# Performance work log

Hardware: AMD Instinct MI355X
Metric: run time of the kernel (lower is better)

Reference implementation:

```python
import jax, jax.numpy as jnp
from jax import lax

D_MODEL = 2048
BATCH = 2
SEQ = 4096
DEC_BATCH = 8
DEC_SEQ = 1
PAST_LEN = 16384

HEAD_DIM = 64
D_RWKV = D_MODEL // 2
D_ATT = D_MODEL - D_RWKV
D_MIX = D_RWKV + D_ATT
N_RWKV_HEADS = D_RWKV // HEAD_DIM
N_ATT_HEADS = D_ATT // HEAD_DIM
LORA_W = 96
LORA_A = 96
SHIFT_W = 3 * D_RWKV + LORA_W + LORA_A
D_IN = SHIFT_W + D_RWKV + 4 * D_ATT
DIL_PATTERNS = ((128, 1), (512, 4), (2048, 16))
WIN_MAX = max(w for w, _ in DIL_PATTERNS)
BLK = 128
RMS_EPS = 1e-6
GN_EPS = 64e-5
L2_EPS = 1e-12


def rms_norm(x, g, eps=RMS_EPS):
    x32 = x.astype(jnp.float32)
    return x32 * lax.rsqrt(jnp.mean(x32 * x32, axis=-1, keepdims=True) + eps) * g.astype(jnp.float32)


def alibi_slopes(n_heads):
    return 2.0 ** (-8.0 * jnp.arange(1, n_heads + 1, dtype=jnp.float32) / n_heads)


def wkv7_scan(S0, r, decay, k, v, a_vec, b_vec):
    def step(S, inp):
        r_t, w_t, k_t, v_t, a_t, b_t = inp
        sa = jnp.einsum('bhij,bhj->bhi', S, a_t)
        S = S * w_t[:, :, None, :] + sa[..., None] * b_t[:, :, None, :] + v_t[..., None] * k_t[:, :, None, :]
        y_t = jnp.einsum('bhij,bhj->bhi', S, r_t)
        return S, y_t
    xs = tuple(jnp.swapaxes(t, 0, 1) for t in (r, decay, k, v, a_vec, b_vec))
    S_T, ys = lax.scan(step, S0, xs)
    return S_T, jnp.swapaxes(ys, 0, 1)


def rwkv7_branch(zs_mix, g_r, S0, w0, w_up, a0, a_up, k_k, k_a, r_k, gn_w, gn_b):
    B, T, _ = zs_mix.shape
    heads = lambda t: t.reshape(B, T, N_RWKV_HEADS, HEAD_DIM)
    r = zs_mix[..., 0:D_RWKV]
    k = zs_mix[..., D_RWKV:2 * D_RWKV]
    v = zs_mix[..., 2 * D_RWKV:3 * D_RWKV]
    wd = zs_mix[..., 3 * D_RWKV:3 * D_RWKV + LORA_W]
    ad = zs_mix[..., 3 * D_RWKV + LORA_W:SHIFT_W]
    w_raw = w0 + jnp.tanh(wd) @ w_up.astype(jnp.float32)
    decay = jnp.exp(-jnp.exp(-jax.nn.softplus(-w_raw) - 0.5))
    a = jax.nn.sigmoid(a0 + ad @ a_up.astype(jnp.float32))
    kk = heads(k * k_k)
    kk = kk / jnp.maximum(jnp.sqrt(jnp.sum(kk * kk, axis=-1, keepdims=True)), L2_EPS)
    k = k * (1.0 + (a - 1.0) * k_a)
    rh, kh, vh, ah = heads(r), heads(k), heads(v), heads(a)
    S_T, y = wkv7_scan(S0, rh, heads(decay), kh, vh, -kk, kk * ah)
    mean = jnp.mean(y, axis=-1, keepdims=True)
    var = jnp.mean(jnp.square(y - mean), axis=-1, keepdims=True)
    y = ((y - mean) * lax.rsqrt(var + GN_EPS)).reshape(B, T, D_RWKV) * gn_w + gn_b
    y = y + (jnp.sum(rh * kh * r_k, axis=-1, keepdims=True) * vh).reshape(B, T, D_RWKV)
    return y * jax.nn.silu(g_r), S_T


def dilated_band_attention(q, k, v, slopes, window, dil):
    B, T, H, D = q.shape
    n_back = window // dil
    L = -(-T // dil)
    nb = -(-L // BLK)
    pad = nb * BLK * dil - T
    blockify = lambda t: jnp.pad(t, ((0, 0), (0, pad), (0, 0), (0, 0))).reshape(B, nb, BLK, dil, H, D)
    with_prev = lambda t: jnp.concatenate(
        [jnp.pad(t, ((0, 0), (1, 0), (0, 0), (0, 0), (0, 0), (0, 0)))[:, :-1], t], axis=2)
    qb = blockify(q)
    kc = with_prev(blockify(k))
    vc = with_prev(blockify(v))
    qi = jnp.arange(BLK)[:, None]
    kj = jnp.arange(2 * BLK)[None, :]
    off = BLK + qi - kj
    valid = ((off >= 0) & (off <= n_back))[None] & ((jnp.arange(nb)[:, None, None] > 0) | (kj[None] >= BLK))
    bias = -slopes[:, None, None] * (off * dil).astype(jnp.float32)[None]
    s = jnp.einsum('bnqrhd,bnkrhd->bnrhqk', qb, kc) + bias[None, None, None]
    s = jnp.where(valid[None, :, None, None], s, -jnp.inf)
    lse = jax.nn.logsumexp(s, axis=-1)
    p = jnp.exp(s - lse[..., None])
    o = jnp.einsum('bnrhqk,bnkrhd->bnqrhd', p, vc).reshape(B, nb * BLK * dil, H, D)[:, :T]
    lse = jnp.transpose(lse, (0, 1, 4, 2, 3)).reshape(B, nb * BLK * dil, H)[:, :T]
    return o, lse


def dilated_gather_attention(q, k_ext, v_ext, slopes, window, dil, buf):
    S = q.shape[1]
    n_keys = window // dil + 1
    offs = jnp.arange(n_keys) * dil
    idx = buf + jnp.arange(S)[:, None] - offs[None, :]
    valid = idx >= 0
    idx = jnp.maximum(idx, 0)
    kg = k_ext[:, idx]
    vg = v_ext[:, idx]
    s = jnp.einsum('bshd,bsjhd->bshj', q, kg) - slopes[None, None, :, None] * offs.astype(jnp.float32)[None, None, None, :]
    s = jnp.where(valid[None, :, None, :], s, -jnp.inf)
    lse = jax.nn.logsumexp(s, axis=-1)
    p = jnp.exp(s - lse[..., None])
    return jnp.einsum('bshj,bsjhd->bshd', p, vg), lse


def mixer_layer(x, shift_prev, S0, k_past, v_past, norm_w, w_in, mu_shift, w0, w_up, a0, a_up,
                k_k, k_a, r_k, gn_w, gn_b, q_norm, k_norm, w_out):
    B, T, _ = x.shape
    xn = rms_norm(x, norm_w).astype(w_in.dtype)
    z = jnp.einsum('btd,de->bte', xn, w_in).astype(jnp.float32)
    zs = z[..., :SHIFT_W]
    zs_prev = jnp.concatenate([shift_prev.astype(jnp.float32)[:, None], zs[:, :-1]], axis=1)
    zs_mix = zs + mu_shift.astype(jnp.float32) * (zs_prev - zs)
    o0 = SHIFT_W
    g_r = z[..., o0:o0 + D_RWKV]
    o0 += D_RWKV
    q = z[..., o0:o0 + D_ATT].reshape(B, T, N_ATT_HEADS, HEAD_DIM)
    ka = z[..., o0 + D_ATT:o0 + 2 * D_ATT].reshape(B, T, N_ATT_HEADS, HEAD_DIM)
    va = z[..., o0 + 2 * D_ATT:o0 + 3 * D_ATT].reshape(B, T, N_ATT_HEADS, HEAD_DIM)
    g_a = z[..., o0 + 3 * D_ATT:o0 + 4 * D_ATT]

    y_r, S_T = rwkv7_branch(zs_mix, g_r, S0, w0, w_up, a0, a_up, k_k, k_a, r_k, gn_w, gn_b)

    qn = rms_norm(q, q_norm) * (HEAD_DIM ** -0.5)
    kn = rms_norm(ka, k_norm)
    slopes = alibi_slopes(N_ATT_HEADS)
    if k_past is None:
        outs = [dilated_band_attention(qn, kn, va, slopes, w, d) for w, d in DIL_PATTERNS]
        keep = min(WIN_MAX, T)
        k_rows, v_rows = kn[:, T - keep:], va[:, T - keep:]
    else:
        buf = k_past.shape[1]
        k_ext = jnp.concatenate([k_past.astype(jnp.float32), kn], axis=1)
        v_ext = jnp.concatenate([v_past.astype(jnp.float32), va], axis=1)
        outs = [dilated_gather_attention(qn, k_ext, v_ext, slopes, w, d, buf) for w, d in DIL_PATTERNS]
        k_rows, v_rows = kn, va
    o_stack = jnp.stack([o for o, _ in outs])
    lse_stack = jnp.stack([l for _, l in outs])
    mix_w = jax.nn.softmax(lse_stack, axis=0)
    o_att = jnp.sum(mix_w[..., None] * o_stack, axis=0).reshape(B, T, D_ATT) * jax.nn.silu(g_a)

    mix = jnp.concatenate([y_r, o_att], axis=-1).astype(w_out.dtype)
    y = x + jnp.einsum('bte,ed->btd', mix, w_out).astype(x.dtype)
    return y, S_T, zs[:, -1], k_rows, v_rows


def setup_inputs(seed: int = 0) -> dict:
    key = jax.random.key(seed)
    ks = jax.random.split(key, 24)
    f32 = jnp.float32
    buf = min(WIN_MAX, PAST_LEN)
    nrm = lambda k, shape, s: s * jax.random.normal(k, shape, f32)
    return {
        'x_prompt': nrm(ks[0], (BATCH, SEQ, D_MODEL), 1.0),
        'x_sample': nrm(ks[1], (DEC_BATCH, DEC_SEQ, D_MODEL), 1.0),
        'state_wkv': nrm(ks[2], (DEC_BATCH, N_RWKV_HEADS, HEAD_DIM, HEAD_DIM), 0.3),
        'state_shift': nrm(ks[3], (DEC_BATCH, SHIFT_W), 1.0),
        'cache_k_win': nrm(ks[4], (DEC_BATCH, buf, N_ATT_HEADS, HEAD_DIM), 1.0),
        'cache_v_win': nrm(ks[5], (DEC_BATCH, buf, N_ATT_HEADS, HEAD_DIM), 1.0),
        'norm_w': 1.0 + nrm(ks[6], (D_MODEL,), 0.05),
        'w_in': nrm(ks[7], (D_MODEL, D_IN), D_MODEL ** -0.5),
        'mu_shift': jax.random.uniform(ks[8], (SHIFT_W,), f32, 0.0, 1.0),
        'w0': jax.random.uniform(ks[9], (D_RWKV,), f32, -2.5, 0.5),
        'w_up': nrm(ks[10], (LORA_W, D_RWKV), 0.5 * LORA_W ** -0.5),
        'a0': nrm(ks[11], (D_RWKV,), 0.5),
        'a_up': nrm(ks[12], (LORA_A, D_RWKV), 0.5 * LORA_A ** -0.5),
        'k_k': 0.85 + nrm(ks[13], (D_RWKV,), 0.05),
        'k_a': 1.0 + nrm(ks[14], (D_RWKV,), 0.05),
        'r_k': nrm(ks[15], (N_RWKV_HEADS, HEAD_DIM), 0.1),
        'gn_w': 1.0 + nrm(ks[16], (D_RWKV,), 0.05),
        'gn_b': nrm(ks[17], (D_RWKV,), 0.05),
        'q_norm': 1.0 + nrm(ks[18], (HEAD_DIM,), 0.05),
        'k_norm': 1.0 + nrm(ks[19], (HEAD_DIM,), 0.05),
        'w_out': nrm(ks[20], (D_MIX, D_MODEL), D_MIX ** -0.5),
    }


def reference(x_prompt, x_sample, state_wkv, state_shift, cache_k_win, cache_v_win,
              norm_w, w_in, mu_shift, w0, w_up, a0, a_up, k_k, k_a, r_k, gn_w, gn_b,
              q_norm, k_norm, w_out):
    weights = (norm_w, w_in, mu_shift, w0, w_up, a0, a_up, k_k, k_a, r_k, gn_w, gn_b, q_norm, k_norm, w_out)
    B = x_prompt.shape[0]
    shift0 = jnp.zeros((B, SHIFT_W), jnp.float32)
    S0 = jnp.zeros((B, N_RWKV_HEADS, HEAD_DIM, HEAD_DIM), jnp.float32)
    y_prompt, wkv_p, shift_p, k_p, v_p = mixer_layer(x_prompt, shift0, S0, None, None, *weights)
    y_sample, wkv_s, shift_s, k_s, v_s = mixer_layer(
        x_sample, state_shift, state_wkv.astype(jnp.float32), cache_k_win, cache_v_win, *weights)
    return (y_prompt, y_sample,
            wkv_p.astype(state_wkv.dtype), shift_p.astype(state_shift.dtype),
            k_p.astype(cache_k_win.dtype), v_p.astype(cache_v_win.dtype),
            wkv_s.astype(state_wkv.dtype), shift_s.astype(state_shift.dtype),
            k_s.astype(cache_k_win.dtype), v_s.astype(cache_v_win.dtype))
```

## Files before the change

### kernel.hip

```cpp
#define PROBE_DUP 0
#include <hip/hip_runtime.h>
#include <hip/hip_cooperative_groups.h>
#include <cstdio>
#include <cstdint>
namespace cg = cooperative_groups;
namespace pg8 {
#define PG8_LAS __attribute__((address_space(3)))
typedef unsigned short bf16_t;
typedef short bf16x8 __attribute__((ext_vector_type(8)));
typedef float f32x4 __attribute__((ext_vector_type(4)));
typedef unsigned u32x4 __attribute__((ext_vector_type(4)));
constexpr int BM = 256, BK = 64, HALF = 128, HTB = HALF * BK * 2, STAGE_BYTES = 8 * HTB, NXCD = 8, WGM = 8;
__host__ __device__ __forceinline__ int lds_byte(int r, int c) { const int st = (r >> 4) * 2 + (c >> 5), rr = r & 15, cc = c & 31, ob = rr * 64 + cc * 2; return st * 1024 + (ob ^ (((ob >> 9) & 1) << 5)); }
__host__ __device__ __forceinline__ void stage_rc(int b, int& R, int& C) { const int st = b / 1024, sb = b % 1024, swz = sb ^ (((sb >> 9) & 1) << 5); R = (st >> 1) * 16 + swz / 64; C = (st & 1) * 32 + (swz % 64) / 2; }
__host__ __device__ __forceinline__ int perm32(int rho) { const int n = rho >> 4, i = rho & 15; return 8 * (i >> 2) + 4 * n + (i & 3); }

struct Unit { int pm, pn; };
struct Gemm { const bf16_t* A; const bf16_t* Bt; int M, N, K; };

struct StaticOrder {
    int nM, nN, nwg, G, c;
    __host__ __device__ void init(int M, int N, int G_, int c_) { nM = M / BM; nN = N / BM; nwg = nM * nN; G = G_; c = c_; }
    __host__ __device__ bool next(int i, Unit& u) const {
        const long L = (long)i * G + c; if (L >= nwg) return false;
// ... 59 lines not shown
    for (;;) {
        const bool has_next = S.next(ui + 1, nxt);
        const char* nA = has_next ? (const char*)g.A + (size_t)nxt.pm * tstep : cA; const char* nB = has_next ? (const char*)g.Bt + (size_t)nxt.pn * tstep : cB;
        for (int t = 0; t < nt; t += 2) {
            const bool last = (t == nt - 2);
            const char* a1 = cA + (size_t)(t + 1) * kstep;
            const char* a2 = last ? nA : cA + (size_t)(t + 2) * kstep; const char* b2 = last ? nB : cB + (size_t)(t + 2) * kstep;
            const char* a3 = a2 + kstep; const char* b3 = b2 + kstep;
            if (last && has_next) S.a_ready(nxt);
            if constexpr (SP2) {
            PG8_LDB(B0, 0, 0); PG8_LDB(B1, 0, 1); PG8_SCHED; PG8_LDA(At, 0, 0); PG8_STAGE(PG8_SA(1, 1), a1 + hstep, voffA);
            PG8_WAIT_V(8); PG8_WAIT_L(0); PG8_BAR; PG8_MMA(0, 0, At, B0); PG8_MMA(0, 1, At, B1); PG8_BAR; PG8_SCHED;
            PG8_LDA(At, 0, 1); PG8_STAGE(PG8_SB(0, 0), b2, voffB); PG8_STAGE(PG8_SB(0, 1), b2 + hstep, voffB); PG8_STAGE(PG8_SA(0, 0), a2, voffA);
            PG8_WAIT_V(8); PG8_WAIT_L(0); PG8_BAR; PG8_MMA(1, 0, At, B0); PG8_MMA(1, 1, At, B1); PG8_BAR; PG8_SCHED;
            PG8_LDB(B0, 1, 0); PG8_LDB(B1, 1, 1); PG8_SCHED; PG8_LDA(At, 1, 0); PG8_STAGE(PG8_SA(0, 1), a2 + hstep, voffA);
            PG8_WAIT_V(8); PG8_WAIT_L(0); PG8_BAR; PG8_MMA(0, 0, At, B0); PG8_MMA(0, 1, At, B1); PG8_BAR; PG8_SCHED;
            PG8_LDA(At, 1, 1); PG8_STAGE(PG8_SB(1, 0), b3, voffB); PG8_STAGE(PG8_SB(1, 1), b3 + hstep, voffB); PG8_STAGE(PG8_SA(1, 0), a3, voffA);
            PG8_WAIT_V(8); PG8_WAIT_L(0); PG8_BAR; PG8_MMA(1, 0, At, B0); PG8_MMA(1, 1, At, B1); PG8_BAR; PG8_SCHED;
            } else {
            PG8_LDB(B0, 0, 0); PG8_SCHED; PG8_LDA(At, 0, 0); PG8_STAGE(PG8_SA(1, 1), a1 + hstep, voffA);
            PG8_WAIT_L(8); PG8_BAR; PG8_WAIT_L(0); PG8_MMA(0, 0, At, B0); PG8_BAR; PG8_SCHED;
            PG8_LDB(B1, 0, 1); PG8_STAGE(PG8_SB(0, 0), b2, voffB);
            PG8_BAR; PG8_WAIT_L(0); PG8_MMA(0, 1, At, B1); PG8_BAR;
            PG8_LDA(At, 0, 1); PG8_STAGE(PG8_SA(0, 0), a2, voffA);
            PG8_BAR; PG8_WAIT_L(0); PG8_MMA(1, 0, At, B0); PG8_BAR; PG8_SCHED;
            PG8_STAGE(PG8_SB(0, 1), b2 + hstep, voffB);
            PG8_WAIT_V(6); PG8_BAR; PG8_MMA(1, 1, At, B1); PG8_BAR;
            PG8_LDB(B0, 1, 0); PG8_SCHED; PG8_LDA(At, 1, 0); PG8_STAGE(PG8_SA(0, 1), a2 + hstep, voffA);
            PG8_WAIT_L(8); PG8_BAR; PG8_WAIT_L(0); PG8_MMA(0, 0, At, B0); PG8_BAR; PG8_SCHED;
            PG8_LDB(B1, 1, 1); PG8_STAGE(PG8_SB(1, 0), b3, voffB);
            PG8_BAR; PG8_WAIT_L(0); PG8_MMA(0, 1, At, B1); PG8_BAR;
            PG8_LDA(At, 1, 1); PG8_STAGE(PG8_SA(1, 0), a3, voffA);
            PG8_BAR; PG8_WAIT_L(0); PG8_MMA(1, 0, At, B0); PG8_BAR; PG8_SCHED;
            PG8_STAGE(PG8_SB(1, 1), b3 + hstep, voffB);
            PG8_WAIT_V(6); PG8_BAR; PG8_MMA(1, 1, At, B1); PG8_BAR;
            }
        }
        if constexpr (ALIGN_EPI) { if (wr == 0) PG8_BAR; }
        if constexpr (!Epi::AFTER_DRAIN) { E(acc, cur, wr, wc, fr, fq); S.done(cur); }
        if (!has_next) break;
#pragma unroll
        for (int a = 0; a < 2; ++a)
#pragma unroll
            for (int b = 0; b < 2; ++b)
#pragma unroll
                for (int m = 0; m < 4; ++m)
#pragma unroll
                    for (int n = 0; n < 2; ++n) acc[a][b][m][n] = (f32x4){0.f, 0.f, 0.f, 0.f};
        cur = nxt; cA = nA; cB = nB; ++ui;
        if constexpr (ALIGN_EPI) { if (wr == 1) PG8_BAR; }
    }
    PG8_WAIT_V(0);
    if constexpr (!ALIGN_EPI) { if (wr == 0) PG8_BAR; }
    PG8_BAR;
    if constexpr (Epi::AFTER_DRAIN) { E.fused(acc, cur, wr, wc, fr, fq, lds, wid, lane); S.done(cur); }
#undef PG8_SA
#undef PG8_SB
#undef PG8_STAGE
#undef PG8_LDA
#undef PG8_LDB
#undef PG8_MMA
#undef PG8_WAIT_V
#undef PG8_WAIT_L
#undef PG8_BAR
#undef PG8_SCHED
}
}
#define GAS __attribute__((address_space(1)))
#define LAS __attribute__((address_space(3)))
typedef unsigned short bf16_t;
typedef short bf16x8 __attribute__((ext_vector_type(8)));
typedef short s16x4 __attribute__((ext_vector_type(4)));
typedef float f32x4 __attribute__((ext_vector_type(4)));
typedef unsigned u32x4 __attribute__((ext_vector_type(4)));
typedef unsigned u32x2 __attribute__((ext_vector_type(2)));
typedef _Float16 h16;
typedef _Float16 h16x4 __attribute__((ext_vector_type(4)));

constexpr int NW = 8, NT = 512;
constexpr int DM = 2048, TSEQ = 4096, MP = 8192, MS = 8, MTOT = 8200, MPAD = 8448;
constexpr int SHW = 3264, NPAD = 8448, DR = 1024;
constexpr size_t MiB = 1u << 20;
constexpr size_t WS_XN = 0, WS_WIN = 33 * MiB, WS_E = 0, WS_WOUT = 97 * MiB, WS_WUP = 105 * MiB, WS_AUP = 105 * MiB + 512 * 1024;
constexpr size_t WS_ZS = 106 * MiB, WS_YR = 106 * MiB, WS_MIX = 159 * MiB, WS_QN = 192 * MiB, WS_KN = WS_QN + 17301504, WS_VA = WS_KN + 17301504, WS_END = 242 * MiB;
constexpr int O_Y = 0, O_YS = 16777216, O_WKVP = 16793600, O_SHP = 16924672, O_KP = 16931200, O_VP = 21125504, O_WKVS = 25319808, O_SHS = 25844096, O_KS = 25870208, O_VS = 25878400;
constexpr int LDS_BYTES = 147456;
constexpr int ESTRIDE = 768;

__device__ __forceinline__ unsigned f2bf(float f) { unsigned u = __builtin_bit_cast(unsigned, f); return (u + 0x7fffu + ((u >> 16) & 1u)) >> 16; }
__device__ __forceinline__ unsigned pk2(float lo, float hi) { return f2bf(lo) | (f2bf(hi) << 16); }
__device__ __forceinline__ float bf2f(unsigned short b) { return __builtin_bit_cast(float, (unsigned)b << 16); }
__device__ __forceinline__ float bflo(unsigned w) { return __builtin_bit_cast(float, w << 16); }
__device__ __forceinline__ float bfhi(unsigned w) { return __builtin_bit_cast(float, w & 0xffff0000u); }
__device__ __forceinline__ float wave_sum(float v) {
#pragma unroll
    for (int o = 1; o < 64; o <<= 1) v += __shfl_xor(v, o);
    return v;
}
__device__ __forceinline__ float wave_max(float v) {
#pragma unroll
    for (int o = 1; o < 64; o <<= 1) v = fmaxf(v, __shfl_xor(v, o));
    return v;
}
__device__ __forceinline__ float silu_f(float x) { return x / (1.f + __expf(-x)); }
__device__ __forceinline__ float sigmoid_f(float x) { return 1.f / (1.f + __expf(-x)); }
#define LDS_WAIT() asm volatile("s_waitcnt lgkmcnt(0)" ::: "memory")

struct EpiIn {
    static constexpr bool PERM = true, AFTER_DRAIN = false;
    bf16_t *zs, *mixg, *qn, *kn, *va; float* out; const float *qnw, *knw;
    __device__ __forceinline__ void shift_out(int row, int col, f32x4 v0, f32x4 v1) const {
        float* dst = nullptr;
        if (row == TSEQ - 1) dst = out + O_SHP + col;
        else if (row == 2 * TSEQ - 1) dst = out + O_SHP + SHW + col;
        else if (row >= MP && row < MTOT) dst = out + O_SHS + (row - MP) * SHW + col;
        if (dst) { *(f32x4*)dst = v0; *(f32x4*)(dst + 4) = v1; }
    }
    __device__ __forceinline__ void operator()(const f32x4 (&acc)[2][2][4][2], const pg8::Unit& u, int wr, int wc, int fr, int fq) const {
        const int pn = u.pn, sec = pn >> 2;
        const int rowb = u.pm * 256 + wr * 64 + fr;
        if (pn == 32) {
#pragma unroll
            for (int ai = 0; ai < 2; ++ai)
#pragma unroll
                for (int m = 0; m < 4; ++m) { const int row = rowb + ai * 128 + m * 16;
#pragma unroll
                    for (int bj = 0; bj < 2; ++bj) { const int p0 = 128 * bj + 32 * wc + 8 * fq;
                        if (p0 < 192) { const f32x4 v0 = acc[ai][bj][m][0], v1 = acc[ai][bj][m][1];
                            u32x4 w; w.x = pk2(v0[0], v0[1]); w.y = pk2(v0[2], v0[3]); w.z = pk2(v1[0], v1[1]); w.w = pk2(v1[2], v1[3]);
                            *(u32x4*)(zs + (size_t)row * SHW + 3072 + p0) = w;
                            shift_out(row, 3072 + p0, v0, v1); } } }
            return;
        }
        const int lcb = (pn & 3) * 256 + wc * 64 + fq * 8;
        if (sec <= 2) {
#pragma unroll
            for (int ai = 0; ai < 2; ++ai)
#pragma unroll
                for (int m = 0; m < 4; ++m) { const int row = rowb + ai * 128 + m * 16;
#pragma unroll
                    for (int bj = 0; bj < 2; ++bj) { const int col = sec * 1024 + lcb + bj * 32; const f32x4 v0 = acc[ai][bj][m][0], v1 = acc[ai][bj][m][1];
                        u32x4 w; w.x = pk2(v0[0], v0[1]); w.y = pk2(v0[2], v0[3]); w.z = pk2(v1[0], v1[1]); w.w = pk2(v1[2], v1[3]);
                        *(u32x4*)(zs + (size_t)row * SHW + col) = w;
                        shift_out(row, col, v0, v1); } }
        } else if (sec == 3 || sec == 7) {
            const int cb = (sec == 7 ? 1024 : 0) + lcb;
#pragma unroll
            for (int ai = 0; ai < 2; ++ai)
#pragma unroll
                for (int m = 0; m < 4; ++m) { const int row = rowb + ai * 128 + m * 16;
#pragma unroll
                    for (int bj = 0; bj < 2; ++bj) { const f32x4 v0 = acc[ai][bj][m][0], v1 = acc[ai][bj][m][1];
                        u32x4 w; w.x = pk2(silu_f(v0[0]), silu_f(v0[1])); w.y = pk2(silu_f(v0[2]), silu_f(v0[3])); w.z = pk2(silu_f(v1[0]), silu_f(v1[1])); w.w = pk2(silu_f(v1[2]), silu_f(v1[3]));
                        *(u32x4*)(mixg + (size_t)row * 2048 + cb + bj * 32) = w; } }
        } else if (sec == 6) {
#pragma unroll
            for (int ai = 0; ai < 2; ++ai)
#pragma unroll
                for (int m = 0; m < 4; ++m) { const int row = rowb + ai * 128 + m * 16;
                    float* dst = nullptr; const int t = row & (TSEQ - 1);
                    if (row < MP) { if (t >= 2048) dst = out + O_VP + ((size_t)((row >> 12) * 2048 + (t - 2048))) * 1024; }
                    else if (row < MTOT) dst = out + O_VS + (size_t)(row - MP) * 1024;
#pragma unroll
                    for (int bj = 0; bj < 2; ++bj) { const int col = lcb + bj * 32; const f32x4 v0 = acc[ai][bj][m][0], v1 = acc[ai][bj][m][1];
                        u32x4 w; w.x = pk2(v0[0], v0[1]); w.y = pk2(v0[2], v0[3]); w.z = pk2(v1[0], v1[1]); w.w = pk2(v1[2], v1[3]);
                        *(u32x4*)(va + (size_t)row * 1024 + col) = w;
                        if (dst) { *(f32x4*)(dst + col) = v0; *(f32x4*)(dst + col + 4) = v1; } } }
// ... 194 lines not shown
#pragma unroll 1
    for (int p = 0; p < 3; ++p) {
        const int d = p == 0 ? 1 : (p == 1 ? 4 : 16);
        const float sd = slope * (float)d;
#pragma unroll 1
        for (int tt = 0; tt < 2; ++tt) {
            const int tile = 2 * wave + tt;
            const int base = p == 0 ? 16 * tile : (p == 1 ? 64 * (tile >> 2) + (tile & 3) : tile);
            const int tok0 = tb + base;
            const bf16_t* qp = qn + (size_t)(mb + tok0 + q * d) * 1024 + h * 64 + 8 * g;
            const bf16x8 qa = *(const bf16x8*)qp, qb = *(const bf16x8*)(qp + 32);
            float m_run = -INFINITY, l_run = 0.f;
            f32x4 O[4];
#pragma unroll
            for (int i = 0; i < 4; ++i) O[i] = (f32x4){0.f, 0.f, 0.f, 0.f};
#pragma unroll 1
            for (int ks = 0; ks < 9; ++ks) {
                int kt = tok0 + (16 * ks + q - 128) * d; kt = kt < 0 ? 0 : kt;
                const bf16_t* kp = kn + (size_t)(mb + kt) * 1024 + h * 64 + 8 * g;
                const bf16x8 ka = *(const bf16x8*)kp, kb = *(const bf16x8*)(kp + 32);
                int vt = tok0 + (16 * ks + (lane >> 2) - 128) * d; vt = vt < 0 ? 0 : vt;
                const bf16_t* vp = va + (size_t)(mb + vt) * 1024 + h * 64 + 16 * (lane & 3);
                const u32x4 v0 = *(const u32x4*)vp, v1 = *(const u32x4*)(vp + 8);
                asm volatile("" ::: "memory");
                *(LAS u32x4*)(vst + (lane >> 2) * 144 + (lane & 3) * 32) = v0; *(LAS u32x4*)(vst + (lane >> 2) * 144 + (lane & 3) * 32 + 16) = v1;
                f32x4 S = (f32x4){0.f, 0.f, 0.f, 0.f};
                S = __builtin_amdgcn_mfma_f32_16x16x32_bf16(ka, qa, S, 0, 0, 0);
                S = __builtin_amdgcn_mfma_f32_16x16x32_bf16(kb, qb, S, 0, 0, 0);
                float s[4]; float mx = -INFINITY;
#pragma unroll
                for (int c = 0; c < 4; ++c) { const int ki = 16 * ks + 4 * g + c; const int off = q + 128 - ki; const int ktok = tok0 + (ki - 128) * d;
                    const bool valid = (off >= 0) && (off <= 128) && (ktok >= 0);
                    s[c] = valid ? S[c] - sd * (float)off : -INFINITY; mx = fmaxf(mx, s[c]); }
                mx = fmaxf(mx, __shfl_xor(mx, 16)); mx = fmaxf(mx, __shfl_xor(mx, 32));
                const float m_new = fmaxf(m_run, mx);
                float sc = 1.f, pe[4] = {0.f, 0.f, 0.f, 0.f};
                if (m_new > -INFINITY) { sc = __expf(m_run - m_new);
#pragma unroll
                    for (int c = 0; c < 4; ++c) pe[c] = __expf(s[c] - m_new); }
                l_run = l_run * sc + ((pe[0] + pe[1]) + (pe[2] + pe[3])); m_run = m_new;
#pragma unroll
                for (int i = 0; i < 4; ++i) O[i] = O[i] * sc;
                u32x2 pw; pw.x = pk2(pe[0], pe[1]); pw.y = pk2(pe[2], pe[3]);
                const s16x4 pb = __builtin_bit_cast(s16x4, pw);
                LDS_WAIT(); asm volatile("" ::: "memory");
#pragma unroll
                for (int blk = 0; blk < 4; ++blk) {
                    const s16x4 vtr = tr_read(vst + (4 * g + ((lane & 15) >> 2)) * 144 + (16 * blk + 4 * (lane & 3)) * 2);
                    O[blk] = __builtin_amdgcn_mfma_f32_16x16x16bf16_1k(vtr, pb, O[blk], 0, 0, 0);
                }
                LDS_WAIT(); asm volatile("" ::: "memory");
            }
            l_run += __shfl_xor(l_run, 16); l_run += __shfl_xor(l_run, 32);
            const int ti = base + q * d;
            LAS float* ar = accL + ti * ACC_PITCH + 4 * g;
            if (p == 0) {
#pragma unroll
                for (int blk = 0; blk < 4; ++blk) *(LAS f32x4*)(ar + 16 * blk) = O[blk];
                if (g == 0) { mL[ti] = m_run; lL[ti] = l_run; }
            } else {
                const float mo = mL[ti], lo = lL[ti];
                const float mn = fmaxf(mo, m_run), ao = __expf(mo - mn), an = __expf(m_run - mn);
#pragma unroll
                for (int blk = 0; blk < 4; ++blk) { const f32x4 old = *(LAS f32x4*)(ar + 16 * blk); *(LAS f32x4*)(ar + 16 * blk) = old * ao + O[blk] * an; }
                LDS_WAIT(); asm volatile("" ::: "memory");
                if (g == 0) { mL[ti] = mn; lL[ti] = lo * ao + l_run * an; }
            }
        }
        __syncthreads();
    }
    {
        const int ti = tid >> 1, hf = tid & 1;
        const float inv = 1.f / lL[ti];
        const size_t go = (size_t)(mb + tb + ti) * 2048 + 1024 + h * 64 + 32 * hf; const bf16_t* gp = mixg + go; bf16_t* op = mixo + go;
        const LAS float* ar = accL + ti * ACC_PITCH + 32 * hf;
#pragma unroll
        for (int c8 = 0; c8 < 4; ++c8) { const F8 gt = ld_bf8(gp + 8 * c8); const f32x4 o0 = *(const LAS f32x4*)(ar + 8 * c8) * inv * gt.a, o1 = *(const LAS f32x4*)(ar + 8 * c8 + 4) * inv * gt.b;
            u32x4 w; w.x = pk2(o0[0], o0[1]); w.y = pk2(o0[2], o0[3]); w.z = pk2(o1[0], o1[1]); w.w = pk2(o1[2], o1[3]);
            *(u32x4*)(op + 8 * c8) = w; }
    }
    __syncthreads();
}

__device__ __forceinline__ void attn_sample(int task, const bf16_t* qn, const bf16_t* kn, const bf16_t* va, const bf16_t* mixg, bf16_t* mixo, const float* ck, const float* cv, LAS unsigned char* ldsw, int lane) {
    const int sb = task >> 4, h = task & 15; const int m = MP + sb;
    LAS float* sq = (LAS float*)ldsw; LAS float* sc = sq + 64;
    sq[lane] = bf2f(qn[(size_t)m * 1024 + h * 64 + lane]);
    LDS_WAIT(); asm volatile("" ::: "memory");
    const float slope = exp2f(-0.5f * (float)(h + 1));
    float mx = -INFINITY;
#pragma unroll 1
    for (int p = 0; p < 3; ++p) { const int d = p == 0 ? 1 : (p == 1 ? 4 : 16);
#pragma unroll 1
        for (int chk = 0; chk < 3; ++chk) { const int j = 64 * chk + lane;
            float s = -INFINITY;
            if (j <= 128) { float dot = 0.f;
                if (j == 0) { const bf16_t* kr = kn + (size_t)m * 1024 + h * 64;
#pragma unroll 8
                    for (int e = 0; e < 64; ++e) dot += sq[e] * bf2f(kr[e]); }
                else { const float* kr = ck + (((size_t)sb * 2048 + (2048 - j * d)) * 16 + h) * 64;
#pragma unroll 4
                    for (int e4 = 0; e4 < 16; ++e4) { const f32x4 kv = *(const f32x4*)(kr + 4 * e4); dot += sq[4 * e4] * kv.x + sq[4 * e4 + 1] * kv.y + sq[4 * e4 + 2] * kv.z + sq[4 * e4 + 3] * kv.w; } }
                s = dot - slope * (float)(j * d); }
            sc[p * 192 + j] = s; mx = fmaxf(mx, s); } }
    mx = wave_max(mx);
    float den = 0.f;
#pragma unroll 1
    for (int i = lane; i < 576; i += 64) { const float pv = __expf(sc[i] - mx); sc[i] = pv; den += pv; }
    den = wave_sum(den);
    LDS_WAIT(); asm volatile("" ::: "memory");
    float acc = 0.f;
#pragma unroll 1
    for (int p = 0; p < 3; ++p) { const int d = p == 0 ? 1 : (p == 1 ? 4 : 16);
        acc += sc[p * 192] * bf2f(va[(size_t)m * 1024 + h * 64 + lane]);
#pragma unroll 8
        for (int j = 1; j <= 128; ++j) acc += sc[p * 192 + j] * cv[(((size_t)sb * 2048 + (2048 - j * d)) * 16 + h) * 64 + lane]; }
    const size_t go = (size_t)m * 2048 + 1024 + h * 64 + lane;
    mixo[go] = (bf16_t)f2bf(acc / den * bf2f(mixg[go]));
    LDS_WAIT(); asm volatile("" ::: "memory");
}

template <int CTRL> __device__ __forceinline__ float dpp_mov(float v) { return __builtin_bit_cast(float, __builtin_amdgcn_update_dpp(0, __builtin_bit_cast(int, v), CTRL, 0xF, 0xF, true)); }
__device__ __forceinline__ float red16(float v) { v += dpp_mov<0xB1>(v); v += dpp_mov<0x4E>(v); v += dpp_mov<0x141>(v); v += dpp_mov<0x140>(v); return v; }
struct StepIn { h16x4 w, k, a, b, r; h16 v; };
__device__ __forceinline__ float do_step(float (&S)[4], const StepIn& in) {
    float sa = 0.f;
#pragma unroll
    for (int c = 0; c < 4; ++c) sa = fmaf(S[c], (float)in.a[c], sa);
    sa = red16(sa);
    const float v = (float)in.v; float y = 0.f;
#pragma unroll
    for (int c = 0; c < 4; ++c) { float t = fmaf(v, (float)in.k[c], S[c]); asm("" : "+v"(t)); t = fmaf(sa, (float)in.b[c], t); asm("" : "+v"(t));
        S[c] = fmaf(-(float)in.w[c], S[c], t); asm("" : "+v"(S[c])); y = fmaf(S[c], (float)in.r[c], y); }
    return red16(y);
}
__device__ __forceinline__ void scan_one(const unsigned char* rec, int rq, const float* S0, float* Sout, float* yp, int lane) {
    const int rr = lane >> 4, jq = lane & 15, i = 4 * rq + rr;
    float S[4]; { const f32x4 s = *(const f32x4*)(S0 + i * 64 + 4 * jq); S[0] = s.x; S[1] = s.y; S[2] = s.z; S[3] = s.w; }
    StepIn in; in.w = *(const h16x4*)(rec + jq * 8); in.k = *(const h16x4*)(rec + 128 + jq * 8); in.a = *(const h16x4*)(rec + 256 + jq * 8); in.b = *(const h16x4*)(rec + 384 + jq * 8);
    in.r = *(const h16x4*)(rec + 512 + jq * 8); in.v = *(const h16*)(rec + 640 + i * 2);
    const float y = do_step(S, in); if (jq == 0) yp[i] = y;
    *(f32x4*)(Sout + i * 64 + 4 * jq) = (f32x4){S[0], S[1], S[2], S[3]};
}
constexpr int SC_CH = 32, SC_CHB = SC_CH * ESTRIDE, SC_NCH = TSEQ / SC_CH;
__device__ __forceinline__ void scan_pair(int pair, const unsigned char* Eb, float* out, float* yraw, LAS unsigned char* lds, int wave, int lane) {
    const int bh = pair >> 3, rq = ((pair & 7) << 1) + (wave & 1);
    const unsigned char* base = Eb + (size_t)bh * TSEQ * ESTRIDE;
    const int rr = lane >> 4, jq = lane & 15, i = 4 * rq + rr;
    float S[4] = {0.f, 0.f, 0.f, 0.f};
    float* yp = yraw + (size_t)((bh >> 4) * TSEQ) * 1024 + (bh & 15) * 64 + i;
#define SC_ISSUE(kc) do { const int _kc = (kc) < SC_NCH ? (kc) : SC_NCH - 1; const unsigned char* _g = base + (size_t)_kc * SC_CHB; LAS unsigned char* _l = lds + ((kc) & 3) * SC_CHB; \
        _Pragma("unroll") for (int _p = 0; _p < 4; ++_p) { const int _x = (4 * (wave - 2) + _p) * 64; \
            __builtin_amdgcn_global_load_lds((const unsigned*)(_g + (size_t)(_x + lane) * 16), (LAS unsigned*)(_l + _x * 16), 16, 0, 0); } } while (0)
    if (wave >= 2) { SC_ISSUE(0); SC_ISSUE(1); SC_ISSUE(2); asm volatile("s_waitcnt vmcnt(8)" ::: "memory"); }
    __builtin_amdgcn_s_barrier(); asm volatile("" ::: "memory");
#pragma unroll 1
    for (int k = 0; k < SC_NCH; ++k) {
        if (wave >= 2) { SC_ISSUE(k + 3); asm volatile("s_waitcnt vmcnt(8)" ::: "memory"); }
        else {
            const LAS unsigned char* bp = lds + (k & 3) * SC_CHB;
#pragma unroll 8
            for (int s = 0; s < SC_CH; ++s) {
                const LAS unsigned char* p = bp + s * ESTRIDE;
                StepIn in; in.w = *(const LAS h16x4*)(p + jq * 8); in.k = *(const LAS h16x4*)(p + 128 + jq * 8); in.a = *(const LAS h16x4*)(p + 256 + jq * 8); in.b = *(const LAS h16x4*)(p + 384 + jq * 8);
                in.r = *(const LAS h16x4*)(p + 512 + jq * 8); in.v = *(const LAS h16*)(p + 640 + i * 2);
                const float y = do_step(S, in); yp[(size_t)(k * SC_CH + s) * 1024] = y;
            }
        }
        asm volatile("" ::: "memory"); __builtin_amdgcn_s_barrier(); asm volatile("" ::: "memory");
    }
    if (wave >= 2) asm volatile("s_waitcnt vmcnt(0)" ::: "memory");
    if (wave < 2) *(f32x4*)(out + O_WKVP + (size_t)bh * 4096 + i * 64 + 4 * jq) = (f32x4){S[0], S[1], S[2], S[3]};
    __builtin_amdgcn_s_barrier(); asm volatile("" ::: "memory");
#undef SC_ISSUE
}

__device__ __forceinline__ void fin_task(int m, int h, const float* yraw, const unsigned char* Eb, bf16_t* mixg, const float* gn_w, const float* gn_b, const float* r_k, int lane) {
    const int ch = h * 64 + lane;
    const float y = yraw[(size_t)m * 1024 + ch];
    const float mean = wave_sum(y) * (1.f / 64.f); const float dlt = y - mean;
    const float var = wave_sum(dlt * dlt) * (1.f / 64.f);
    const float yn = dlt * rsqrtf(var + 64e-5f) * gn_w[ch] + gn_b[ch];
    const h16* e = (const h16*)(Eb + e_rec(m, h) * ESTRIDE);
    const float r = (float)e[256 + lane], k = (float)e[64 + lane], v = (float)e[320 + lane];
    const float bonus = wave_sum(r * k * r_k[ch]) * v;
    bf16_t* gp = mixg + (size_t)m * 2048 + ch;
    *gp = (bf16_t)f2bf((yn + bonus) * bf2f(*gp));
}

struct Args { const float* in[21]; float* out; unsigned char* ws; };
__global__ void __launch_bounds__(NT, 2) mk_fwd(Args a) {
    extern __shared__ __attribute__((aligned(16))) unsigned char lds_raw[];
    LAS unsigned char* lds = (LAS unsigned char*)lds_raw;
    cg::grid_group grid = cg::this_grid();
    const int tid = threadIdx.x, lane = tid & 63, wave = __builtin_amdgcn_readfirstlane(tid >> 6);
    const int G = gridDim.x, bx = blockIdx.x;
    unsigned char* ws = a.ws; float* out = a.out;
    bf16_t* xn = (bf16_t*)(ws + WS_XN); bf16_t* winT = (bf16_t*)(ws + WS_WIN); bf16_t* woutT = (bf16_t*)(ws + WS_WOUT);
    bf16_t* wupT = (bf16_t*)(ws + WS_WUP); bf16_t* aupT = (bf16_t*)(ws + WS_AUP);
    bf16_t* zs = (bf16_t*)(ws + WS_ZS); float* yraw = (float*)(ws + WS_YR); bf16_t* mixg = (bf16_t*)(ws + WS_MIX);
    bf16_t* qn = (bf16_t*)(ws + WS_QN); bf16_t* kn = (bf16_t*)(ws + WS_KN); bf16_t* va = (bf16_t*)(ws + WS_VA);
    unsigned char* Eb = ws + WS_E;

#ifndef PROBE_DUP
#define PROBE_DUP 0
#endif
    for (int rep = 0; rep < (PROBE_DUP == 7 ? 2 : 1); ++rep)
    p0_prologue(a.in[0], a.in[1], a.in[6], a.in[7], a.in[10], a.in[12], a.in[20], ws, lds, G, bx, wave, lane, tid);
    grid.sync();
    for (int rep = 0; rep < (PROBE_DUP == 5 ? 2 : 1); ++rep)
    { pg8::Gemm g{xn, winT, MPAD, NPAD, DM}; pg8::StaticOrder S; S.init(MPAD, NPAD, G, bx);
      EpiIn E{zs, mixg, qn, kn, va, out, a.in[18], a.in[19]};
      pg8::gemm_phase<EpiIn, pg8::StaticOrder, true, true>(lds, g, S, E); }
    grid.sync();
    for (int rep = 0; rep < (PROBE_DUP == 3 ? 2 : 1); ++rep)
    for (int u = bx; u < 513; u += G) prep_unit(u, zs, Eb, wupT, aupT, a.in[3], a.in[8], a.in[9], a.in[11], a.in[13], a.in[14], wave, lane);
#if PROBE_DUP == 2 || PROBE_DUP == 4
    grid.sync();
#endif
#if PROBE_DUP == 2
    for (int u = bx; u < 512; u += G) attn_unit(u, qn, kn, va, mixg, zs, lds, wave, lane, tid);
#endif
    for (int u = bx; u < 512; u += G) attn_unit(u, qn, kn, va, mixg, mixg, lds, wave, lane, tid);
#if PROBE_DUP == 4
    if (wave == 0) for (int t = bx; t < 128; t += G) attn_sample(t, qn, kn, va, mixg, zs, a.in[4], a.in[5], lds, lane);
#endif
    if (wave == 0) for (int t = bx; t < 128; t += G) attn_sample(t, qn, kn, va, mixg, mixg, a.in[4], a.in[5], lds, lane);
    grid.sync();
    for (int rep = 0; rep < (PROBE_DUP == 1 ? 2 : 1); ++rep) {
        for (int gw = bx * NW + wave; gw < 2048; gw += G * NW) { const int sbh = gw >> 4, rq = gw & 15, sb = sbh >> 4, h = sbh & 15;
            scan_one(Eb + e_rec(MP + sb, h) * ESTRIDE, rq, a.in[2] + (size_t)sbh * 4096, out + O_WKVS + (size_t)sbh * 4096, yraw + (size_t)(MP + sb) * 1024 + h * 64, lane); }
        const int vcu = (G % 8 == 0) ? (bx % 8) * (G / 8) + bx / 8 : bx;
        for (int pair = vcu; pair < 256; pair += G) scan_pair(pair, Eb, out, yraw, lds, wave, lane);
    }
    grid.sync();
    for (int t = bx * NW + wave; t < MTOT * 16; t += G * NW) fin_task(t >> 4, t & 15, yraw, Eb, mixg, a.in[16], a.in[17], a.in[15], lane);
    grid.sync();
    for (int rep = 0; rep < (PROBE_DUP == 6 ? 2 : 1); ++rep)
    { pg8::Gemm g{mixg, woutT, MPAD, DM, DM}; pg8::StaticOrder S; S.init(MPAD, DM, G, bx);
      EpiOut E{a.in[0], a.in[1], out};
      pg8::gemm_phase<EpiOut, pg8::StaticOrder, true, true>(lds, g, S, E); }
}

extern "C" void kernel_launch(void* const* d_in, const int* in_sizes, int n_in, void* d_out, int out_size, void* d_ws, size_t ws_size, hipStream_t stream) {
    static int grid = 0;
    if (grid == 0) {
        if (n_in != 21 || ws_size < WS_END) { fprintf(stderr, "kernel_launch: unexpected n_in %d / ws %zu\n", n_in, ws_size); grid = -1; return; }
        int dev = 0, cus = 0, per_cu = 0;
        (void)hipGetDevice(&dev); (void)hipDeviceGetAttribute(&cus, hipDeviceAttributeMultiprocessorCount, dev);
        (void)hipFuncSetAttribute((const void*)mk_fwd, hipFuncAttributeMaxDynamicSharedMemorySize, LDS_BYTES);
        (void)hipOccupancyMaxActiveBlocksPerMultiprocessor(&per_cu, (const void*)mk_fwd, NT, LDS_BYTES);
        if (per_cu < 1) { fprintf(stderr, "kernel_launch: occupancy query reports %d\n", per_cu); per_cu = 1; }
        grid = cus * 1;
        (void)hipGetLastError();
    }
    if (grid < 0) return;
    Args a{};
    for (int i = 0; i < 21; ++i) a.in[i] = (const float*)d_in[i];
    a.out = (float*)d_out; a.ws = (unsigned char*)d_ws;
    void* args[] = {&a};
    hipError_t e = hipLaunchCooperativeKernel((const void*)mk_fwd, dim3(grid), dim3(NT), args, LDS_BYTES, stream);
    if (e != hipSuccess) fprintf(stderr, "cooperative launch failed: %s (grid %d)\n", hipGetErrorString(e), grid);
}
```

Baseline: 1.315 ms.

## Split decode attention across waves, vectorize finalize per token, GEMV sample out-proj

Decode-sample windowed attention, previously one wave per (batch,head) doing serial work, is split into 15 partial tasks per head. Each partial writes its max, denominator and output to a workspace buffer, and a later phase merges them. The RWKV finalize step now handles one token per wave with vectorized loads and quad reductions, where it previously used one wave per (token,head). The output-projection GEMM now covers only the prompt rows (8192 instead of 8448 padded), and the 8 sample rows go through a separate wave-level GEMV, cutting wasted padded tiles. This adds a small workspace region and an extra merge pass.

```diff
diff --git a/kernel.hip b/kernel.hip
--- a/kernel.hip
+++ b/kernel.hip
@@ -165,7 +165,7 @@
 constexpr int SHW = 3264, NPAD = 8448, DR = 1024;
 constexpr size_t MiB = 1u << 20;
 constexpr size_t WS_XN = 0, WS_WIN = 33 * MiB, WS_E = 0, WS_WOUT = 97 * MiB, WS_WUP = 105 * MiB, WS_AUP = 105 * MiB + 512 * 1024;
-constexpr size_t WS_ZS = 106 * MiB, WS_YR = 106 * MiB, WS_MIX = 159 * MiB, WS_QN = 192 * MiB, WS_KN = WS_QN + 17301504, WS_VA = WS_KN + 17301504, WS_END = 242 * MiB;
+constexpr size_t WS_ZS = 106 * MiB, WS_YR = 106 * MiB, WS_MIX = 159 * MiB, WS_QN = 192 * MiB, WS_KN = WS_QN + 17301504, WS_VA = WS_KN + 17301504, WS_PART = 242 * MiB, WS_END = 243 * MiB;
 constexpr int O_Y = 0, O_YS = 16777216, O_WKVP = 16793600, O_SHP = 16924672, O_KP = 16931200, O_VP = 21125504, O_WKVS = 25319808, O_SHS = 25844096, O_KS = 25870208, O_VS = 25878400;
 constexpr int LDS_BYTES = 147456;
 constexpr int ESTRIDE = 768;
@@ -526,42 +526,39 @@
     __syncthreads();
 }
 
-__device__ __forceinline__ void attn_sample(int task, const bf16_t* qn, const bf16_t* kn, const bf16_t* va, const bf16_t* mixg, bf16_t* mixo, const float* ck, const float* cv, LAS unsigned char* ldsw, int lane) {
-    const int sb = task >> 4, h = task & 15; const int m = MP + sb;
-    LAS float* sq = (LAS float*)ldsw; LAS float* sc = sq + 64;
-    sq[lane] = bf2f(qn[(size_t)m * 1024 + h * 64 + lane]);
-    LDS_WAIT(); asm volatile("" ::: "memory");
+constexpr int SA_KC = 26, SA_NKC = 5, SA_NPART = 15, SA_TASKS = 128 * SA_NPART, SA_PSTRIDE = 66;
+__device__ __forceinline__ void attn_sample_part(int task, const bf16_t* qn, const bf16_t* kn, const bf16_t* va, const float* ck, const float* cv, float* part, int lane) {
+    const int sbh = task / SA_NPART, pk = task % SA_NPART, p = pk / SA_NKC, kc = pk % SA_NKC;
+    const int sb = sbh >> 4, h = sbh & 15, m = MP + sb; const int d = p == 0 ? 1 : (p == 1 ? 4 : 16);
+    const float ql = bf2f(qn[(size_t)m * 1024 + h * 64 + lane]);
     const float slope = exp2f(-0.5f * (float)(h + 1));
-    float mx = -INFINITY;
-#pragma unroll 1
-    for (int p = 0; p < 3; ++p) { const int d = p == 0 ? 1 : (p == 1 ? 4 : 16);
-#pragma unroll 1
-        for (int chk = 0; chk < 3; ++chk) { const int j = 64 * chk + lane;
-            float s = -INFINITY;
-            if (j <= 128) { float dot = 0.f;
-                if (j == 0) { const bf16_t* kr = kn + (size_t)m * 1024 + h * 64;
-#pragma unroll 8
-                    for (int e = 0; e < 64; ++e) dot += sq[e] * bf2f(kr[e]); }
-                else { const float* kr = ck + (((size_t)sb * 2048 + (2048 - j * d)) * 16 + h) * 64;
-#pragma unroll 4
-                    for (int e4 = 0; e4 < 16; ++e4) { const f32x4 kv = *(const f32x4*)(kr + 4 * e4); dot += sq[4 * e4] * kv.x + sq[4 * e4 + 1] * kv.y + sq[4 * e4 + 2] * kv.z + sq[4 * e4 + 3] * kv.w; } }
-                s = dot - slope * (float)(j * d); }
-            sc[p * 192 + j] = s; mx = fmaxf(mx, s); } }
-    mx = wave_max(mx);
-    float den = 0.f;
-#pragma unroll 1
-    for (int i = lane; i < 576; i += 64) { const float pv = __expf(sc[i] - mx); sc[i] = pv; den += pv; }
-    den = wave_sum(den);
-    LDS_WAIT(); asm volatile("" ::: "memory");
-    float acc = 0.f;
-#pragma unroll 1
-    for (int p = 0; p < 3; ++p) { const int d = p == 0 ? 1 : (p == 1 ? 4 : 16);
-        acc += sc[p * 192] * bf2f(va[(size_t)m * 1024 + h * 64 + lane]);
-#pragma unroll 8
-        for (int j = 1; j <= 128; ++j) acc += sc[p * 192 + j] * cv[(((size_t)sb * 2048 + (2048 - j * d)) * 16 + h) * 64 + lane]; }
-    const size_t go = (size_t)m * 2048 + 1024 + h * 64 + lane;
-    mixo[go] = (bf16_t)f2bf(acc / den * bf2f(mixg[go]));
-    LDS_WAIT(); asm volatile("" ::: "memory");
+    float kv[SA_KC];
+#pragma unroll
+    for (int jj = 0; jj < SA_KC; ++jj) { const int j = SA_KC * kc + jj; const int jc = j > 128 ? 128 : j;
+        kv[jj] = (jc == 0) ? bf2f(kn[(size_t)m * 1024 + h * 64 + lane]) : ck[(((size_t)sb * 2048 + (2048 - jc * d)) * 16 + h) * 64 + lane]; }
+    float sc[SA_KC]; float mx = -INFINITY;
+#pragma unroll
+    for (int jj = 0; jj < SA_KC; ++jj) { const int j = SA_KC * kc + jj; const float dot = wave_sum(ql * kv[jj]);
+        sc[jj] = (j <= 128) ? dot - slope * (float)(j * d) : -INFINITY; mx = fmaxf(mx, sc[jj]); }
+#pragma unroll
+    for (int jj = 0; jj < SA_KC; ++jj) { const int j = SA_KC * kc + jj; const int jc = j > 128 ? 128 : j;
+        kv[jj] = (jc == 0) ? bf2f(va[(size_t)m * 1024 + h * 64 + lane]) : cv[(((size_t)sb * 2048 + (2048 - jc * d)) * 16 + h) * 64 + lane]; }
+    float o = 0.f, l = 0.f;
+#pragma unroll
+    for (int jj = 0; jj < SA_KC; ++jj) { const float pe = __expf(sc[jj] - mx); l += pe; o = fmaf(pe, kv[jj], o); }
+    float* pp = part + (size_t)task * SA_PSTRIDE;
+    pp[lane] = o; if (lane == 0) { pp[64] = mx; pp[65] = l; }
+}
+__device__ __forceinline__ void attn_sample_combine(int sbh, const float* part, bf16_t* mixg, int lane) {
+    const float* pp = part + (size_t)sbh * SA_NPART * SA_PSTRIDE;
+    float M = -INFINITY;
+#pragma unroll
+    for (int i = 0; i < SA_NPART; ++i) M = fmaxf(M, pp[i * SA_PSTRIDE + 64]);
+    float o = 0.f, l = 0.f;
+#pragma unroll
+    for (int i = 0; i < SA_NPART; ++i) { const float w = __expf(pp[i * SA_PSTRIDE + 64] - M); o = fmaf(w, pp[i * SA_PSTRIDE + lane], o); l = fmaf(w, pp[i * SA_PSTRIDE + 65], l); }
+    const size_t go = (size_t)(MP + (sbh >> 4)) * 2048 + 1024 + (sbh & 15) * 64 + lane;
+    mixg[go] = (bf16_t)f2bf(o / l * bf2f(mixg[go]));
 }
 
 template <int CTRL> __device__ __forceinline__ float dpp_mov(float v) { return __builtin_bit_cast(float, __builtin_amdgcn_update_dpp(0, __builtin_bit_cast(int, v), CTRL, 0xF, 0xF, true)); }
@@ -619,17 +616,48 @@
 #undef SC_ISSUE
 }
 
-__device__ __forceinline__ void fin_task(int m, int h, const float* yraw, const unsigned char* Eb, bf16_t* mixg, const float* gn_w, const float* gn_b, const float* r_k, int lane) {
-    const int ch = h * 64 + lane;
-    const float y = yraw[(size_t)m * 1024 + ch];
-    const float mean = wave_sum(y) * (1.f / 64.f); const float dlt = y - mean;
-    const float var = wave_sum(dlt * dlt) * (1.f / 64.f);
-    const float yn = dlt * rsqrtf(var + 64e-5f) * gn_w[ch] + gn_b[ch];
-    const h16* e = (const h16*)(Eb + e_rec(m, h) * ESTRIDE);
-    const float r = (float)e[256 + lane], k = (float)e[64 + lane], v = (float)e[320 + lane];
-    const float bonus = wave_sum(r * k * r_k[ch]) * v;
-    bf16_t* gp = mixg + (size_t)m * 2048 + ch;
-    *gp = (bf16_t)f2bf((yn + bonus) * bf2f(*gp));
+template <int CTRL> __device__ __forceinline__ float dpp_mov(float v);
+__device__ __forceinline__ float quad_sum(float v) { v += dpp_mov<0xB1>(v); v += dpp_mov<0x4E>(v); return v; }
+__device__ __forceinline__ void fin_token(int m, const float* yraw, const unsigned char* Eb, bf16_t* mixg, const float* gn_w, const float* gn_b, const float* r_k, int lane) {
+    const int h = lane >> 2, qt = lane & 3, ch0 = lane * 16;
+    f32x4 y[4];
+#pragma unroll
+    for (int i = 0; i < 4; ++i) y[i] = *(const f32x4*)(yraw + (size_t)m * 1024 + ch0 + 4 * i);
+    const unsigned char* e = Eb + e_rec(m, h) * ESTRIDE + qt * 32;
+    const u32x4 rr0 = *(const u32x4*)(e + 512), rr1 = *(const u32x4*)(e + 528), kk0 = *(const u32x4*)(e + 128), kk1 = *(const u32x4*)(e + 144), vv0 = *(const u32x4*)(e + 640), vv1 = *(const u32x4*)(e + 656);
+    bf16_t* gp = mixg + (size_t)m * 2048 + ch0;
+    const F8 g0 = ld_bf8(gp), g1 = ld_bf8(gp + 8);
+    float s = 0.f;
+#pragma unroll
+    for (int i = 0; i < 4; ++i) s += (y[i].x + y[i].y) + (y[i].z + y[i].w);
+    const float mean = quad_sum(s) * (1.f / 64.f);
+    float q = 0.f;
+#pragma unroll
+    for (int i = 0; i < 4; ++i) { y[i] = y[i] - mean; q += (y[i].x * y[i].x + y[i].y * y[i].y) + (y[i].z * y[i].z + y[i].w * y[i].w); }
+    const float rstd = rsqrtf(quad_sum(q) * (1.f / 64.f) + 64e-5f);
+    typedef _Float16 h16x8 __attribute__((ext_vector_type(8)));
+    const h16x8 r0 = __builtin_bit_cast(h16x8, rr0), r1 = __builtin_bit_cast(h16x8, rr1), k0 = __builtin_bit_cast(h16x8, kk0), k1 = __builtin_bit_cast(h16x8, kk1), v0 = __builtin_bit_cast(h16x8, vv0), v1 = __builtin_bit_cast(h16x8, vv1);
+    float bs = 0.f;
+#pragma unroll
+    for (int i = 0; i < 8; ++i) { bs = fmaf((float)r0[i] * (float)k0[i], r_k[ch0 + i], bs); bs = fmaf((float)r1[i] * (float)k1[i], r_k[ch0 + 8 + i], bs); }
+    bs = quad_sum(bs);
+    float o[16];
+#pragma unroll
+    for (int i = 0; i < 16; ++i) { const float yn = y[i >> 2][i & 3] * rstd * gn_w[ch0 + i] + gn_b[ch0 + i];
+        const float vv = i < 8 ? (float)v0[i & 7] : (float)v1[i & 7]; const float gt = i < 4 ? g0.a[i & 3] : (i < 8 ? g0.b[i & 3] : (i < 12 ? g1.a[i & 3] : g1.b[i & 3]));
+        o[i] = (yn + bs * vv) * gt; }
+    u32x4 w0, w1; w0.x = pk2(o[0], o[1]); w0.y = pk2(o[2], o[3]); w0.z = pk2(o[4], o[5]); w0.w = pk2(o[6], o[7]); w1.x = pk2(o[8], o[9]); w1.y = pk2(o[10], o[11]); w1.z = pk2(o[12], o[13]); w1.w = pk2(o[14], o[15]);
+    *(u32x4*)gp = w0; *(u32x4*)(gp + 8) = w1;
+}
+__device__ __forceinline__ void outproj_sample_col(int d, const bf16_t* mixg, const bf16_t* woutT, const float* xs, float* out, int lane) {
+    float acc[8] = {0.f, 0.f, 0.f, 0.f, 0.f, 0.f, 0.f, 0.f};
+#pragma unroll
+    for (int i = 0; i < 4; ++i) { const int e0 = 8 * lane + 512 * i; const F8 w = ld_bf8(woutT + (size_t)d * DM + e0);
+#pragma unroll
+        for (int r = 0; r < 8; ++r) { const F8 x = ld_bf8(mixg + (size_t)(MP + r) * DM + e0);
+            acc[r] += (w.a[0] * x.a[0] + w.a[1] * x.a[1]) + (w.a[2] * x.a[2] + w.a[3] * x.a[3]) + (w.b[0] * x.b[0] + w.b[1] * x.b[1]) + (w.b[2] * x.b[2] + w.b[3] * x.b[3]); } }
+#pragma unroll
+    for (int r = 0; r < 8; ++r) { const float t = wave_sum(acc[r]); if (lane == r) out[O_YS + r * DM + d] = t + xs[r * DM + d]; }
 }
 
 struct Args { const float* in[21]; float* out; unsigned char* ws; };
@@ -644,7 +672,7 @@
     bf16_t* wupT = (bf16_t*)(ws + WS_WUP); bf16_t* aupT = (bf16_t*)(ws + WS_AUP);
     bf16_t* zs = (bf16_t*)(ws + WS_ZS); float* yraw = (float*)(ws + WS_YR); bf16_t* mixg = (bf16_t*)(ws + WS_MIX);
     bf16_t* qn = (bf16_t*)(ws + WS_QN); bf16_t* kn = (bf16_t*)(ws + WS_KN); bf16_t* va = (bf16_t*)(ws + WS_VA);
-    unsigned char* Eb = ws + WS_E;
+    unsigned char* Eb = ws + WS_E; float* part = (float*)(ws + WS_PART);
 
 #ifndef PROBE_DUP
 #define PROBE_DUP 0
@@ -657,6 +685,7 @@
       EpiIn E{zs, mixg, qn, kn, va, out, a.in[18], a.in[19]};
       pg8::gemm_phase<EpiIn, pg8::StaticOrder, true, true>(lds, g, S, E); }
     grid.sync();
+    for (int t = bx * NW + wave; t < SA_TASKS; t += G * NW) attn_sample_part(t, qn, kn, va, a.in[4], a.in[5], part, lane);
     for (int rep = 0; rep < (PROBE_DUP == 3 ? 2 : 1); ++rep)
     for (int u = bx; u < 513; u += G) prep_unit(u, zs, Eb, wupT, aupT, a.in[3], a.in[8], a.in[9], a.in[11], a.in[13], a.in[14], wave, lane);
 #if PROBE_DUP == 2 || PROBE_DUP == 4
@@ -666,10 +695,6 @@
     for (int u = bx; u < 512; u += G) attn_unit(u, qn, kn, va, mixg, zs, lds, wave, lane, tid);
 #endif
     for (int u = bx; u < 512; u += G) attn_unit(u, qn, kn, va, mixg, mixg, lds, wave, lane, tid);
-#if PROBE_DUP == 4
-    if (wave == 0) for (int t = bx; t < 128; t += G) attn_sample(t, qn, kn, va, mixg, zs, a.in[4], a.in[5], lds, lane);
-#endif
-    if (wave == 0) for (int t = bx; t < 128; t += G) attn_sample(t, qn, kn, va, mixg, mixg, a.in[4], a.in[5], lds, lane);
     grid.sync();
     for (int rep = 0; rep < (PROBE_DUP == 1 ? 2 : 1); ++rep) {
         for (int gw = bx * NW + wave; gw < 2048; gw += G * NW) { const int sbh = gw >> 4, rq = gw & 15, sb = sbh >> 4, h = sbh & 15;
@@ -678,12 +703,13 @@
         for (int pair = vcu; pair < 256; pair += G) scan_pair(pair, Eb, out, yraw, lds, wave, lane);
     }
     grid.sync();
-    for (int t = bx * NW + wave; t < MTOT * 16; t += G * NW) fin_task(t >> 4, t & 15, yraw, Eb, mixg, a.in[16], a.in[17], a.in[15], lane);
+    for (int t = bx * NW + wave; t < MTOT + 128; t += G * NW) { if (t < MTOT) fin_token(t, yraw, Eb, mixg, a.in[16], a.in[17], a.in[15], lane); else attn_sample_combine(t - MTOT, part, mixg, lane); }
     grid.sync();
     for (int rep = 0; rep < (PROBE_DUP == 6 ? 2 : 1); ++rep)
-    { pg8::Gemm g{mixg, woutT, MPAD, DM, DM}; pg8::StaticOrder S; S.init(MPAD, DM, G, bx);
+    { pg8::Gemm g{mixg, woutT, MP, DM, DM}; pg8::StaticOrder S; S.init(MP, DM, G, bx);
       EpiOut E{a.in[0], a.in[1], out};
       pg8::gemm_phase<EpiOut, pg8::StaticOrder, true, true>(lds, g, S, E); }
+    for (int d = bx * NW + wave; d < DM; d += G * NW) outproj_sample_col(d, mixg, woutT, a.in[1], out, lane);
 }
 
 extern "C" void kernel_launch(void* const* d_in, const int* in_sizes, int n_in, void* d_out, int out_size, void* d_ws, size_t ws_size, hipStream_t stream) {
```

New measurement: 1.179 ms. 10.4% less time.
